# Kernel tuning notes

Hardware: AMD Instinct MI355X
Metric: run time of the kernel (lower is better)

The kernel has to match this reference:

```python
"""Hybrid interleaved decoder trunk: 4 pre-norm residual layers cycling through three causal token mixers.

Layer i uses mixer (i mod 3): 0 = chunked causal gMLP spatial gating, 1 = S5-style complex-diagonal SSM with GLU,
2 = DeepSeek-V3-style multi-head latent attention. Each mixer branch is widened Mamba-style: its single combined
input projection also emits a SiLU gate of the branch width that multiplies the branch output before the single
output projection. There is no separate channel mixer. A final RMSNorm closes the trunk.

Inputs: x (BATCH, SEQ, D_MODEL) float32, positions (BATCH, SEQ) int32, per-layer weights.
Output: (BATCH, SEQ, D_MODEL).
"""
import math
import jax, jax.numpy as jnp
from jax import lax

D_MODEL = 1024
BATCH = 4
SEQ = 4096
DEPTH = 4

N_MIXERS = 3
EXPAND = 2
D_INNER = EXPAND * D_MODEL
NORM_EPS = 1e-6

GMLP_CHUNK = 128
GMLP_GROUPS = 8

S5_GROUP = 16
S5_STATE = 64
S5_GROUPS = D_INNER // S5_GROUP
S5_DT_MIN = 1e-3
S5_DT_MAX = 1e-1

MLA_HEADS = 16
MLA_NOPE = 128
MLA_ROPE = 64
MLA_V = D_INNER // MLA_HEADS
MLA_QK_DIM = MLA_NOPE + MLA_ROPE
MLA_Q_RANK = 384
MLA_KV_RANK = 128
MLA_SCALE = MLA_QK_DIM ** -0.5
ROPE_THETA = 10000.0
ATTN_QBLOCK = 128
NEG_INF = -1e30


def _rmsnorm(x, g):
    xf = x.astype(jnp.float32)
    y = xf * lax.rsqrt(jnp.mean(xf * xf, axis=-1, keepdims=True) + NORM_EPS)
    return (y * g.astype(jnp.float32)).astype(x.dtype)


def _layernorm(x, g, b):
    xf = x.astype(jnp.float32)
    mu = jnp.mean(xf, axis=-1, keepdims=True)
    xc = xf - mu
    var = jnp.mean(xc * xc, axis=-1, keepdims=True)
    y = xc * lax.rsqrt(var + NORM_EPS) * g.astype(jnp.float32) + b.astype(jnp.float32)
    return y.astype(x.dtype)


def _rope(x, cos, sin):
    half = x.shape[-1] // 2
    x1 = x[..., :half].astype(jnp.float32)
    x2 = x[..., half:].astype(jnp.float32)
    return jnp.concatenate([x1 * cos - x2 * sin, x2 * cos + x1 * sin], axis=-1).astype(x.dtype)


def _gmlp_mixer(h, w_in, ln_g, ln_b, w_s, b_s, w_out):
    """u * (W_s LN(v) + b) per 128-position chunk, causal lower-triangular W_s per head group, SiLU-gated."""
    bsz, seq, _ = h.shape
    u, v, z = jnp.split(h @ w_in, 3, axis=-1)
    u = jax.nn.gelu(u)
    v = _layernorm(jax.nn.gelu(v), ln_g, ln_b)
    v = v.reshape(bsz, seq // GMLP_CHUNK, GMLP_CHUNK, GMLP_GROUPS, D_INNER // GMLP_GROUPS)
    causal = jnp.tril(jnp.ones((GMLP_CHUNK, GMLP_CHUNK), dtype=bool))
    w = jnp.where(causal[None], w_s, jnp.zeros((), w_s.dtype))
    s = jnp.einsum('gts,bcsgd->bctgd', w, v) + b_s.T[:, :, None]
    s = s.reshape(bsz, seq, D_INNER)
    return (u * s * jax.nn.silu(z)) @ w_out


def _s5_combine(left, right):
    a_l, b_l = left
    a_r, b_r = right
    return a_r * a_l, a_r * b_l + b_r


def _s5_mixer(h, w_in, a_re, a_im, log_step, b_re, b_im, c_re, c_im, d_skip, w_glu, b_glu, w_out):
    """Grouped MIMO complex-diagonal SSM (ZOH), associative scan over positions, Re(Cx)+Du, GLU, SiLU gate."""
    bsz, seq, _ = h.shape
    u, z = jnp.split(h @ w_in, 2, axis=-1)
    uf = u.astype(jnp.float32).reshape(bsz, seq, S5_GROUPS, S5_GROUP)
    lam = lax.complex(a_re.astype(jnp.float32), a_im.astype(jnp.float32))
    step = jnp.exp(log_step.astype(jnp.float32))[:, None]
    lam_bar = jnp.exp(lam * step)
    bmat = lax.complex(b_re.astype(jnp.float32), b_im.astype(jnp.float32))
    b_bar = ((lam_bar - 1.0) / lam)[..., None] * bmat
    bu = lax.complex(jnp.einsum('blgh,gph->lbgp', uf, jnp.real(b_bar)),
                     jnp.einsum('blgh,gph->lbgp', uf, jnp.imag(b_bar)))
    a_elems = jnp.broadcast_to(lam_bar, (seq, 1, S5_GROUPS, S5_STATE))
    _, xs = lax.associative_scan(_s5_combine, (a_elems, bu), axis=0)
    y = (jnp.einsum('lbgp,ghp->blgh', jnp.real(xs), c_re.astype(jnp.float32))
         - jnp.einsum('lbgp,ghp->blgh', jnp.imag(xs), c_im.astype(jnp.float32)))
    y = y + d_skip.astype(jnp.float32).reshape(S5_GROUPS, S5_GROUP) * uf
    y = jax.nn.gelu(y.reshape(bsz, seq, D_INNER)).astype(h.dtype)
    y = y * jax.nn.sigmoid(y @ w_glu + b_glu)
    return (y * jax.nn.silu(z)) @ w_out


def _mla_mixer(h, positions, w_in, q_norm_g, w_uq, kv_norm_g, w_ukv, w_out):
    """Multi-head latent attention: low-rank q and kv, decoupled shared rotary key, causal, SiLU-gated."""
    bsz, seq, _ = h.shape
    c_q, c_kv, k_r, z = jnp.split(
        h @ w_in, [MLA_Q_RANK, MLA_Q_RANK + MLA_KV_RANK, MLA_Q_RANK + MLA_KV_RANK + MLA_ROPE], axis=-1)
    q = (_rmsnorm(c_q, q_norm_g) @ w_uq).reshape(bsz, seq, MLA_HEADS, MLA_QK_DIM)
    q_nope, q_rope = q[..., :MLA_NOPE], q[..., MLA_NOPE:]
    kv = (_rmsnorm(c_kv, kv_norm_g) @ w_ukv).reshape(bsz, seq, MLA_HEADS, MLA_NOPE + MLA_V)
    k_nope, v = kv[..., :MLA_NOPE], kv[..., MLA_NOPE:]
    inv_freq = ROPE_THETA ** (-jnp.arange(0, MLA_ROPE, 2, dtype=jnp.float32) / MLA_ROPE)
    ang = positions.astype(jnp.float32)[..., None] * inv_freq
    cos, sin = jnp.cos(ang), jnp.sin(ang)
    q_rope = _rope(q_rope, cos[:, :, None], sin[:, :, None])
    k_r = _rope(k_r, cos, sin)
    n_blk = seq // ATTN_QBLOCK

    def to_blocks(t):
        return t.reshape(bsz, n_blk, ATTN_QBLOCK, *t.shape[2:]).swapaxes(0, 1)

    kpos = jnp.arange(seq)

    def attend(args):
        qn_b, qr_b, blk = args
        s = (jnp.einsum('bqhd,bkhd->bhqk', qn_b, k_nope)
             + jnp.einsum('bqhd,bkd->bhqk', qr_b, k_r)).astype(jnp.float32) * MLA_SCALE
        qpos = blk * ATTN_QBLOCK + jnp.arange(ATTN_QBLOCK)
        s = jnp.where(kpos[None, :] <= qpos[:, None], s, NEG_INF)
        p = jax.nn.softmax(s, axis=-1).astype(v.dtype)
        return jnp.einsum('bhqk,bkhd->bqhd', p, v)

    o = lax.map(attend, (to_blocks(q_nope), to_blocks(q_rope), jnp.arange(n_blk)))
    o = o.swapaxes(0, 1).reshape(bsz, seq, MLA_HEADS * MLA_V)
    return (o * jax.nn.silu(z)) @ w_out


def _gain(key, n):
    return 1.0 + 0.02 * jax.random.normal(key, (n,), jnp.float32)


def _normal(key, shape, scale):
    return jax.random.normal(key, shape, jnp.float32) * scale


def _gmlp_params(key, p):
    k = jax.random.split(key, 7)
    return {
        p + 'norm_g': _gain(k[0], D_MODEL),
        p + 'w_in': _normal(k[1], (D_MODEL, 3 * D_INNER), D_MODEL ** -0.5),
        p + 'ln_g': _gain(k[2], D_INNER),
        p + 'ln_b': _normal(k[3], (D_INNER,), 0.02),
        p + 'w_s': _normal(k[4], (GMLP_GROUPS, GMLP_CHUNK, GMLP_CHUNK), GMLP_CHUNK ** -0.5),
        p + 'b_s': 1.0 + _normal(k[5], (GMLP_GROUPS, GMLP_CHUNK), 0.02),
        p + 'w_out': _normal(k[6], (D_INNER, D_MODEL), D_INNER ** -0.5),
    }


def _s5_params(key, p):
    k = jax.random.split(key, 14)
    n = jnp.arange(S5_STATE, dtype=jnp.float32)
    return {
        p + 'norm_g': _gain(k[0], D_MODEL),
        p + 'w_in': _normal(k[1], (D_MODEL, 2 * D_INNER), D_MODEL ** -0.5),
        p + 'a_re': -0.5 + _normal(k[2], (S5_GROUPS, S5_STATE), 0.01),
        p + 'a_im': math.pi * n[None, :] + _normal(k[3], (S5_GROUPS, S5_STATE), 0.01),
        p + 'log_step': jax.random.uniform(k[4], (S5_GROUPS,), jnp.float32,
                                           math.log(S5_DT_MIN), math.log(S5_DT_MAX)),
        p + 'b_re': _normal(k[5], (S5_GROUPS, S5_STATE, S5_GROUP), (2 * S5_GROUP) ** -0.5),
        p + 'b_im': _normal(k[6], (S5_GROUPS, S5_STATE, S5_GROUP), (2 * S5_GROUP) ** -0.5),
        p + 'c_re': _normal(k[7], (S5_GROUPS, S5_GROUP, S5_STATE), (2 * S5_STATE) ** -0.5),
        p + 'c_im': _normal(k[8], (S5_GROUPS, S5_GROUP, S5_STATE), (2 * S5_STATE) ** -0.5),
        p + 'd_skip': _normal(k[9], (D_INNER,), 1.0),
        p + 'w_glu': _normal(k[10], (D_INNER, D_INNER), D_INNER ** -0.5),
        p + 'b_glu': _normal(k[11], (D_INNER,), 0.02),
        p + 'w_out': _normal(k[12], (D_INNER, D_MODEL), D_INNER ** -0.5),
    }


def _mla_params(key, p):
    k = jax.random.split(key, 7)
    return {
        p + 'norm_g': _gain(k[0], D_MODEL),
        p + 'w_in': _normal(k[1], (D_MODEL, MLA_Q_RANK + MLA_KV_RANK + MLA_ROPE + D_INNER), D_MODEL ** -0.5),
        p + 'q_norm_g': _gain(k[2], MLA_Q_RANK),
        p + 'w_uq': _normal(k[3], (MLA_Q_RANK, MLA_HEADS * MLA_QK_DIM), MLA_Q_RANK ** -0.5),
        p + 'kv_norm_g': _gain(k[4], MLA_KV_RANK),
        p + 'w_ukv': _normal(k[5], (MLA_KV_RANK, MLA_HEADS * (MLA_NOPE + MLA_V)), MLA_KV_RANK ** -0.5),
        p + 'w_out': _normal(k[6], (MLA_HEADS * MLA_V, D_MODEL), D_INNER ** -0.5),
    }


def setup_inputs(seed: int = 0) -> dict:
    key = jax.random.key(seed)
    keys = jax.random.split(key, DEPTH + 4)
    x = jax.random.normal(keys[0], (BATCH, SEQ, D_MODEL), jnp.float32)
    offset = jax.random.randint(keys[1], (BATCH, 1), 0, 1024, dtype=jnp.int32)
    positions = offset + jnp.arange(SEQ, dtype=jnp.int32)[None, :]
    inputs = {'x': x, 'positions': positions}
    makers = (_gmlp_params, _s5_params, _mla_params)
    for i in range(DEPTH):
        inputs.update(makers[i % N_MIXERS](keys[2 + i], 'l%d_' % i))
    inputs['final_norm_g'] = _gain(keys[2 + DEPTH], D_MODEL)
    return inputs


def reference(x, positions,
              l0_norm_g, l0_w_in, l0_ln_g, l0_ln_b, l0_w_s, l0_b_s, l0_w_out,
              l1_norm_g, l1_w_in, l1_a_re, l1_a_im, l1_log_step, l1_b_re, l1_b_im, l1_c_re, l1_c_im,
              l1_d_skip, l1_w_glu, l1_b_glu, l1_w_out,
              l2_norm_g, l2_w_in, l2_q_norm_g, l2_w_uq, l2_kv_norm_g, l2_w_ukv, l2_w_out,
              l3_norm_g, l3_w_in, l3_ln_g, l3_ln_b, l3_w_s, l3_b_s, l3_w_out,
              final_norm_g):
    layer_params = (
        (l0_norm_g, (l0_w_in, l0_ln_g, l0_ln_b, l0_w_s, l0_b_s, l0_w_out)),
        (l1_norm_g, (l1_w_in, l1_a_re, l1_a_im, l1_log_step, l1_b_re, l1_b_im, l1_c_re, l1_c_im,
                     l1_d_skip, l1_w_glu, l1_b_glu, l1_w_out)),
        (l2_norm_g, (l2_w_in, l2_q_norm_g, l2_w_uq, l2_kv_norm_g, l2_w_ukv, l2_w_out)),
        (l3_norm_g, (l3_w_in, l3_ln_g, l3_ln_b, l3_w_s, l3_b_s, l3_w_out)),
    )
    h = x
    for i in range(DEPTH):
        norm_g, p = layer_params[i]
        hn = _rmsnorm(h, norm_g)
        kind = i % N_MIXERS
        if kind == 0:
            y = _gmlp_mixer(hn, *p)
        elif kind == 1:
            y = _s5_mixer(hn, *p)
        else:
            y = _mla_mixer(hn, positions, *p)
        h = h + y
    return _rmsnorm(h, final_norm_g)
```

## Files before the change

### kernel.hip

```cpp
#include <hip/hip_runtime.h>
#include <hip/hip_cooperative_groups.h>
#include <stdint.h>
#include <stdio.h>
namespace cg = cooperative_groups;

typedef unsigned short bf16_t;
typedef __attribute__((ext_vector_type(8))) short bf16x8;
typedef __attribute__((ext_vector_type(16))) float f32x16;
typedef __attribute__((ext_vector_type(4))) unsigned u32x4;

#define DI_ __device__ __forceinline__
#define MFMA32(a, b, c) __builtin_amdgcn_mfma_f32_32x32x16_bf16((a), (b), (c), 0, 0, 0)

constexpr int T_TOK = 16384;
constexpr int DM = 1024;
constexpr int DIN = 2048;
constexpr int SEQ = 4096;
constexpr int LDS_STRIDE = 72;
constexpr int TILE_E = 128 * LDS_STRIDE;
constexpr int NT = 512;
constexpr int SMEM_MAIN = 2 * 512 * LDS_STRIDE * 2;
constexpr int SMEM_BYTES = SMEM_MAIN + 2048 + 16;
constexpr size_t BAR_OFF = 62ull << 20;
constexpr size_t MiB = 1ull << 20;
// ... 284 lines not shown
    const bf16_t* bn = g.Bt + k1 * 64;
    const int toffa = lrow * ldan + gc, toffb = lrow * g.ldb + gc;
    bf16_t* Sn = smem + (k1 & 1) * STAGE;
    const bf16_t* Sc = smem + (kt & 1) * STAGE;
#pragma unroll
    for (int ks = 0; ks < 2; ++ks) {
      if (more) {
#pragma unroll
        for (int q = 0; q < PPK; ++q) {
          const int j = ks * PPK + q;
          if (j < ACH)
            __builtin_amdgcn_global_load_lds((const unsigned*)(an + (size_t)j * 64 * ldan + toffa), (unsigned*)(Sn + (j * NT + tid) * 8), 16, 0, 0);
          else if (j < NPC)
            __builtin_amdgcn_global_load_lds((const unsigned*)(bn + (size_t)(j - ACH) * 64 * g.ldb + toffb), (unsigned*)(Sn + ATILE + ((j - ACH) * NT + tid) * 8), 16, 0, 0);
        }
      }
      const int ko = ks ? koff1 : koff0;
      bf16x8 a[MT], b[NQ];
#pragma unroll
      for (int mt = 0; mt < MT; ++mt) a[mt] = *(const bf16x8*)(Sc + abase + mt * 1024 + ko);
#pragma unroll
      for (int nq = 0; nq < NQ; ++nq) b[nq] = *(const bf16x8*)(Sc + bbase + nq * 1024 + ko);
#pragma unroll
      for (int mt = 0; mt < MT; ++mt)
#pragma unroll
        for (int nq = 0; nq < NQ; ++nq) acc[mt][nq] = MFMA16(a[mt], b[nq], acc[mt][nq]);
      __builtin_amdgcn_sched_barrier(0);
    }
    __syncthreads();
  }
}

template <int ROWS> DI_ bf16_t* wave_stage(bf16_t* smem, int w) { return smem + w * ROWS * LDS_STRIDE; }
DI_ void stage_sync() { asm volatile("s_waitcnt lgkmcnt(0)" ::: "memory"); __builtin_amdgcn_wave_barrier(); }
template <int ROWS, int COLS> DI_ void stage_flush(const bf16_t* st, bf16_t* out, size_t ld, int lane) {
  constexpr int CPR = COLS / 8, RPI = 64 / CPR;
  stage_sync();
#pragma unroll 4
  for (int it = 0; it < ROWS / RPI; ++it) {
    const int row = it * RPI + lane / CPR, ch = lane % CPR;
    const uint4 v = *(const uint4*)(st + row * LDS_STRIDE + ch * 8);
    *(uint4*)(out + (size_t)row * ld + ch * 8) = v;
  }
  stage_sync();
}

template <int ROWS, int COLS> DI_ void stage_load(bf16_t* st, const bf16_t* in, size_t ld, int lane) {
  constexpr int CPR = COLS / 8, RPI = 64 / CPR;
#pragma unroll 4
  for (int it = 0; it < ROWS / RPI; ++it) {
    const int row = it * RPI + lane / CPR, ch = lane % CPR;
    const uint4 v = *(const uint4*)(in + (size_t)row * ld + ch * 8);
    *(uint4*)(st + row * LDS_STRIDE + ch * 8) = v;
  }
  stage_sync();
}
template <int ROWS, class F> DI_ void stage_rowstats(const bf16_t* st, int lane, F f) {
  stage_sync();
#pragma unroll 2
  for (int it = 0; it < ROWS / 8; ++it) {
    const int row = it * 8 + (lane >> 3), ch = lane & 7;
    const uint4 v = *(const uint4*)(st + row * LDS_STRIDE + ch * 8);
    const unsigned u[4] = {v.x, v.y, v.z, v.w};
    float s1 = 0.f, s2 = 0.f;
#pragma unroll
    for (int j = 0; j < 4; ++j) {
      const float a = __uint_as_float(u[j] << 16), b = __uint_as_float(u[j] & 0xffff0000u);
      s1 += a + b; s2 += a * a + b * b;
    }
    s1 += __shfl_xor(s1, 1); s2 += __shfl_xor(s2, 1);
    s1 += __shfl_xor(s1, 2); s2 += __shfl_xor(s2, 2);
    s1 += __shfl_xor(s1, 4); s2 += __shfl_xor(s2, 4);
    if (ch == 0) f(row, s1, s2);
  }
}

#define TILE_IDS() int tid_ = threadIdx.x; asm volatile("" : "+v"(tid_)); const int tid = tid_, lane = tid & 63, w = tid >> 6, r = lane & 31, hf = lane >> 5; (void)tid; (void)w; (void)r; (void)hf;
#define CFG_A() constexpr int WM = 2, WN = 4, MI = 4, NI = 2; const int wm = w / WN, wn = w % WN; (void)wm; (void)wn;
#define CFG_B() constexpr int WM = 4, WN = 2, MI = 2, NI = 2; const int wm = w / WN, wn = w % WN; (void)wm; (void)wn;
#define CFG_A16() constexpr int WM = 2, WN = 4, MT = 8, NQ = 4; const int wm = w / WN, wn = w % WN, r16 = lane & 15, quad = lane >> 4; (void)wm; (void)wn; (void)r16; (void)quad;
#define CFG_B16() constexpr int WM = 4, WN = 2, MT = 4, NQ = 4; const int wm = w / WN, wn = w % WN, r16 = lane & 15, quad = lane >> 4; (void)wm; (void)wn; (void)r16; (void)quad;
#define CFG_C() constexpr int WM = 2, WN = 4, MI = 2, NI = 2; const int wm = w / WN, wn = w % WN; (void)wm; (void)wn;

DI_ void rownorm_phase(const float* src, bf16_t* dst) {
  const int lane = threadIdx.x & 63;
  const int gw = blockIdx.x * 8 + (threadIdx.x >> 6), nw = gridDim.x * 8;
  for (int rr = gw; rr < T_TOK; rr += nw) {
    const int row = (gridDim.x == 256) ? ((((rr >> 3) & 7) + 8 * (rr >> 11)) << 8) + (((rr >> 6) & 31) << 3) + (rr & 7) : rr;
    const float4* s4 = (const float4*)(src + (size_t)row * DM);
    float4 v[4]; float ss = 0.f;
#pragma unroll
    for (int i = 0; i < 4; ++i) { v[i] = s4[lane + i * 64]; ss += v[i].x * v[i].x + v[i].y * v[i].y + v[i].z * v[i].z + v[i].w * v[i].w; }
    ss = red64(ss);
    const float rs = rsqrtf(ss * (1.f / 1024.f) + 1e-6f);
#pragma unroll
    for (int i = 0; i < 4; ++i) {
      uint2 o; o.x = pack2(v[i].x * rs, v[i].y * rs); o.y = pack2(v[i].z * rs, v[i].w * rs);
      *(uint2*)(dst + (size_t)row * DM + (lane + i * 64) * 4) = o;
    }
  }
}

DI_ void finalnorm_phase(float* h, const float* gain) {
  const int lane = threadIdx.x & 63;
  const int gw = blockIdx.x * 8 + (threadIdx.x >> 6), nw = gridDim.x * 8;
  for (int rr = gw; rr < T_TOK; rr += nw) {
    const int row = (gridDim.x == 256) ? ((((rr >> 3) & 7) + 8 * (rr >> 11)) << 8) + (((rr >> 6) & 31) << 3) + (rr & 7) : rr;
    float4* s4 = (float4*)(h + (size_t)row * DM);
    const float4* g4 = (const float4*)gain;
    float4 v[4]; float ss = 0.f;
#pragma unroll
    for (int i = 0; i < 4; ++i) { v[i] = s4[lane + i * 64]; ss += v[i].x * v[i].x + v[i].y * v[i].y + v[i].z * v[i].z + v[i].w * v[i].w; }
    ss = red64(ss);
    const float rs = rsqrtf(ss * (1.f / 1024.f) + 1e-6f);
#pragma unroll
    for (int i = 0; i < 4; ++i) {
      float4 g = g4[lane + i * 64];
      float4 o; o.x = v[i].x * rs * g.x; o.y = v[i].y * rs * g.y; o.z = v[i].z * rs * g.z; o.w = v[i].w * rs * g.w;
      s4[lane + i * 64] = o;
    }
  }
}

enum { MAP_IDENT = 0, MAP_GMLP = 1, MAP_MLA = 2, MAP_UV = 3 };
template <int MAP> DI_ int colmap(int n) {
  if (MAP == MAP_IDENT) return n;
  if (MAP == MAP_GMLP) {
    if (n < 4096) { int wt = n >> 6, rr = n & 63; int ch = wt * 32 + (rr & 31); return (rr < 32) ? ch : 4096 + ch; }
    return 2048 + (n - 4096);
  }
  if (MAP == MAP_MLA) { if (n < 576) return n; if (n < 640 || n >= 2688) return -1; return n - 64; }
    return (n >> 7) * 256 + 128 + (n & 127);
}
template <int MAP> DI_ void convT_phase(const float* src, int K, int Nsrc, int Ndst, const float* gain, bf16_t* dst, float* tile) {
  const int tx = threadIdx.x & 63, ty = threadIdx.x >> 6;
  const int nkb = K >> 7, ntiles = nkb * (Ndst >> 6);
  for (int t = blockIdx.x; t < ntiles; t += gridDim.x) {
    const int kb = t % nkb, nb = t / nkb, k0 = kb * 128, n0 = nb * 64;
    const int sc = colmap<MAP>(n0 + tx);
    __syncthreads();
#pragma unroll
    for (int q = 0; q < 16; ++q) {
      const int kk = ty + q * 8;
      float v = (sc >= 0) ? src[(size_t)(k0 + kk) * Nsrc + sc] : 0.f;
      if (gain) v *= gain[k0 + kk];
      tile[kk * 65 + tx] = v;
    }
    __syncthreads();
#pragma unroll
    for (int q = 0; q < 8; ++q) {
      const int nn = ty + q * 8;
      const unsigned o = pack2(tile[(2 * tx) * 65 + nn], tile[(2 * tx + 1) * 65 + nn]);
      *(unsigned*)(dst + (size_t)(n0 + nn) * K + k0 + 2 * tx) = o;
    }
  }
}

DI_ void gmlp_in_phase(const bf16_t* HB, const bf16_t* WinT, bf16_t* UZ, bf16_t* VgT, float* vstat, bf16_t* smem) {
  TILE_IDS(); CFG_A16();
  for (int t = blockIdx.x; t < 64 * 24; t += gridDim.x) {
    const int q_ = t >> 3, mt_ = (t & 7) + 8 * (q_ & 7), nt = 4 * (q_ >> 5) + ((q_ >> 3) & 3);
    GemmArgs g{HB + (size_t)mt_ * 256 * DM, DM, nullptr, 0, 1 << 30, WinT + (size_t)nt * 256 * DM, DM, 16};
    f32x4 acc[MT][NQ];
    gemm_mainloop16<WM, WN, MT, NQ>(g, smem, acc);
    const int cb = nt * 4 + wn;
    bf16_t* st = wave_stage<128>(smem, w);
    if (cb < 64) {
#pragma unroll
      for (int mt = 0; mt < MT; ++mt)
#pragma unroll
        for (int nq = 0; nq < 2; ++nq)
#pragma unroll
          for (int j = 0; j < 4; ++j)
            st[(mt * 16 + quad * 4 + j) * LDS_STRIDE + nq * 16 + r16] = f2bf(geluf_(acc[mt][nq][j]) * siluf_(acc[mt][nq + 2][j]));
      stage_flush<128, 32>(st, UZ + (size_t)(mt_ * 256 + wm * 128) * DIN + cb * 32, DIN, lane);
    } else {
      const int cbv = cb - 64;
#pragma unroll
      for (int mt = 0; mt < MT; ++mt)
#pragma unroll
        for (int nq = 0; nq < NQ; ++nq) {
          const int d = cbv * 64 + nq * 16 + r16;
          const float v0 = geluf_(acc[mt][nq][0]), v1 = geluf_(acc[mt][nq][1]), v2 = geluf_(acc[mt][nq][2]), v3 = geluf_(acc[mt][nq][3]);
          uint2 o; o.x = pack2(v0, v1); o.y = pack2(v2, v3);
          *(uint2*)(VgT + ((size_t)(mt_ * 2 + wm) * DIN + d) * 128 + mt * 16 + quad * 4) = o;
          bf16_t* sp = st + (mt * 16 + quad * 4) * LDS_STRIDE + nq * 16 + r16;
          sp[0] = (bf16_t)(o.x & 0xffffu); sp[LDS_STRIDE] = (bf16_t)(o.x >> 16);
          sp[2 * LDS_STRIDE] = (bf16_t)(o.y & 0xffffu); sp[3 * LDS_STRIDE] = (bf16_t)(o.y >> 16);
        }
      const int rowg = mt_ * 256 + wm * 128;
      stage_rowstats<128>(st, lane, [&](int row, float s1, float s2) {
        float2 o; o.x = s1; o.y = s2;
        *(float2*)(vstat + ((size_t)(rowg + row) * 32 + cbv) * 2) = o;
      });
      stage_sync();
    }
  }
}

DI_ void gmlp_gate_phase(const float* w_s, const float* b_s, const float* ln_g, const float* ln_b,
                         const bf16_t* VgT, const float* vstat, bf16_t* UZ, bf16_t* smem) {
  TILE_IDS(); CFG_C();
// ... 142 lines not shown
      const int tau = e >> 8, ho = (e >> 4) & 15, hi = e & 15;
      float acc = 0.f;
      for (int pp = 0; pp < 64; ++pp) {
        const float cr = cc_re[ho * 64 + pp], ci = cc_im[ho * 64 + pp];
        const float lr = lp_re[tau * 64 + pp], li = lp_im[tau * 64 + pp];
        const float dr = cr * lr - ci * li, di = cr * li + ci * lr;
        acc += dr * bb_re[pp * 16 + hi] - di * bb_im[pp * 16 + hi];
      }
      if (tau == 0 && ho == hi) acc += d_skip[g * 16 + ho];
      Kt[e] = acc;
    }
    __syncthreads();
    for (int e = half * 32768 + tid; e < (half + 1) * 32768; e += NT) {
      const int n = e >> 8, k = e & 255, t = n >> 4, ho = n & 15, sx = k >> 4, hi = k & 15;
      const float v = (sx <= t) ? Kt[((t - sx) * 16 + ho) * 16 + hi] : 0.f;
      YgT[((size_t)g * 256 + n) * 384 + k] = f2bf(v);
    }
    for (int e = half * 8192 + tid; e < (half + 1) * 8192; e += NT) {
      const int n = e >> 6, pp = e & 63, t = n >> 4, ho = n & 15;
      const float cr = cc_re[ho * 64 + pp], ci = cc_im[ho * 64 + pp];
      const float lr = lp_re[(t + 1) * 64 + pp], li = lp_im[(t + 1) * 64 + pp];
      YgT[((size_t)g * 256 + n) * 384 + 256 + pp] = f2bf(cr * lr - ci * li);
      YgT[((size_t)g * 256 + n) * 384 + 320 + pp] = f2bf(-(cr * li + ci * lr));
    }
    for (int e = half * 8192 + tid; e < (half + 1) * 8192; e += NT) {
      const int pp = e >> 8, k = e & 255, j = k >> 4, hh = k & 15;
      const float lr = lp_re[(15 - j) * 64 + pp], li = lp_im[(15 - j) * 64 + pp];
      const float br = bb_re[pp * 16 + hh], bi = bb_im[pp * 16 + hh];
      WgT[((size_t)g * 128 + pp) * 256 + k] = f2bf(lr * br - li * bi);
      WgT[((size_t)g * 128 + 64 + pp) * 256 + k] = f2bf(lr * bi + li * br);
    }
    if (tid < 64) { lamL[g * 128 + tid] = lp_re[16 * 64 + tid]; lamL[g * 128 + 64 + tid] = lp_im[16 * 64 + tid]; }
  }
}

DI_ void s5_inu_phase(const bf16_t* HB, const bf16_t* WinT, bf16_t* Uc, bf16_t* smem) {
  TILE_IDS(); CFG_A16();
  for (int t = blockIdx.x; t < 64 * 8; t += gridDim.x) {
    const int mt_ = (t & 7) + 8 * (t >> 6), nt = (t >> 3) & 7;
    GemmArgs g{HB + (size_t)mt_ * 256 * DM, DM, nullptr, 0, 1 << 30, WinT + (size_t)nt * 256 * DM, DM, 16};
    f32x4 acc[MT][NQ];
    gemm_mainloop16<WM, WN, MT, NQ>(g, smem, acc);
    {
      bf16_t* st = smem + w * (128 * LDS_STRIDE);
#pragma unroll
      for (int mt = 0; mt < MT; ++mt)
#pragma unroll
        for (int nq = 0; nq < NQ; ++nq)
#pragma unroll
          for (int j = 0; j < 4; ++j) {
            const int rl = mt * 16 + quad * 4 + j, cl = nq * 16 + r16;
            st[((cl >> 4) * 8 + (rl >> 4)) * 256 + (rl & 15) * 16 + (cl & 15)] = f2bf(acc[mt][nq][j]);
          }
      stage_sync();
      const int g0 = (nt * 256 + wn * 64) >> 4, n0 = (mt_ * 256 + wm * 128) >> 4;
#pragma unroll 4
      for (int it = 0; it < 16; ++it) {
        const int blk = it * 2 + (lane >> 5), gl = blk >> 3, nl = blk & 7;
        const uint4 v = *(const uint4*)(st + blk * 256 + (lane & 31) * 8);
        *(uint4*)(Uc + ((size_t)(g0 + gl) * 1024 + n0 + nl) * 256 + (lane & 31) * 8) = v;
      }
      stage_sync();
    }
  }
}
DI_ void s5_inz_phase(const bf16_t* HB, const bf16_t* WinTz, bf16_t* Z, bf16_t* smem) {
  TILE_IDS(); CFG_A16();
  for (int t = blockIdx.x; t < 64 * 8; t += gridDim.x) {
    const int mt_ = (t & 7) + 8 * (t >> 6), nt = (t >> 3) & 7;
    GemmArgs g{HB + (size_t)mt_ * 256 * DM, DM, nullptr, 0, 1 << 30, WinTz + (size_t)nt * 256 * DM, DM, 16};
    f32x4 acc[MT][NQ];
    gemm_mainloop16<WM, WN, MT, NQ>(g, smem, acc);
    bf16_t* st = wave_stage<128>(smem, w);
#pragma unroll
    for (int mt = 0; mt < MT; ++mt)
#pragma unroll
      for (int nq = 0; nq < NQ; ++nq)
#pragma unroll
        for (int j = 0; j < 4; ++j)
          st[(mt * 16 + quad * 4 + j) * LDS_STRIDE + nq * 16 + r16] = f2bf(siluf_(acc[mt][nq][j]));
    stage_flush<128, 64>(st, Z + (size_t)(mt_ * 256 + wm * 128) * DIN + nt * 256 + wn * 64, DIN, lane);
  }
}
DI_ void s5_ygemm_tile(int gi, int mt_, const bf16_t* Uc, const bf16_t* Sx, const bf16_t* YgT, bf16_t* Y, bf16_t* smem);
DI_ void s5_sgemm_phase(const bf16_t* Uc, const bf16_t* WgT, const float* lamL, bf16_t* Sx, const bf16_t* YgT, bf16_t* Y, bf16_t* smem) {
  TILE_IDS(); CFG_B16();
  float* Sl = (float*)smem;
  float* xch = Sl + 256 * 129;
  for (int t = blockIdx.x; t < 128 * 4; t += gridDim.x) {
    const int xq = t & 7, kq = t >> 3;
    const int gi = xq * 16 + (kq >> 2), mt_ = kq & 3;
    GemmArgs g{Uc + ((size_t)gi * 1024 + mt_ * 256) * 256, 256, nullptr, 0, 1 << 30, WgT + (size_t)gi * 128 * 256, 256, 4};
    f32x4 acc[MT][NQ];
    gemm_mainloop16<WM, WN, MT, NQ>(g, smem, acc);
#pragma unroll
    for (int mt = 0; mt < MT; ++mt)
#pragma unroll
      for (int nq = 0; nq < NQ; ++nq)
#pragma unroll
        for (int j = 0; j < 4; ++j)
          Sl[(wm * 64 + mt * 16 + quad * 4 + j) * 129 + wn * 64 + nq * 16 + r16] = acc[mt][nq][j];
    __syncthreads();
    {
      const int pp = tid & 63, seg = tid >> 6;
      const float lr = lamL[gi * 128 + pp], li = lamL[gi * 128 + 64 + pp];
      const float* sp = Sl + (seg * 32) * 129 + pp;
      float xr = 0.f, xi = 0.f;
#pragma unroll 8
      for (int c = 0; c < 32; ++c) { const float sr = sp[c * 129], si = sp[c * 129 + 64]; const float tt = lr * xr - li * xi + sr; xi = lr * xi + li * xr + si; xr = tt; }
      xch[seg * 128 + pp] = xr; xch[seg * 128 + 64 + pp] = xi;
      __syncthreads();
      float ar = lr, ai = li;
#pragma unroll
      for (int q = 0; q < 5; ++q) { const float tt = ar * ar - ai * ai; ai = 2.f * ar * ai; ar = tt; }
      xr = 0.f; xi = 0.f;
      for (int s2 = 0; s2 < seg; ++s2) { const float tt = ar * xr - ai * xi + xch[s2 * 128 + pp]; xi = ar * xi + ai * xr + xch[s2 * 128 + 64 + pp]; xr = tt; }
      bf16_t* base = Sx + ((size_t)(mt_ * 256 + seg * 32) * 128 + gi) * 128 + pp;
#pragma unroll 8
      for (int c = 0; c < 32; ++c) {
        base[(size_t)c * 16384] = f2bf(xr); base[(size_t)c * 16384 + 64] = f2bf(xi);
        const float sr = sp[c * 129], si = sp[c * 129 + 64];
        const float tt = lr * xr - li * xi + sr; xi = lr * xi + li * xr + si; xr = tt;
      }
    }
    asm volatile("s_waitcnt vmcnt(0)" ::: "memory");
    s5_ygemm_tile(gi, mt_, Uc, Sx, YgT, Y, smem);
  }
}
DI_ void s5_scan_phase(bf16_t* Sx, const float* lamL, float* sm) {
  int tid_ = threadIdx.x; asm volatile("" : "+v"(tid_)); const int tid = tid_;
  const int pp = tid & 63, seg = tid >> 6;
  for (int item = blockIdx.x; item < 512; item += gridDim.x) {
    const int b = item >> 7, g = item & 127;
    const float lr = lamL[g * 128 + pp], li = lamL[g * 128 + 64 + pp];
    bf16_t* base = Sx + ((size_t)(b * 256 + seg * 32) * 128 + g) * 128 + pp;
    float xr = 0.f, xi = 0.f;
    for (int c0 = 0; c0 < 32; c0 += 8) {
      float sr[8], si[8];
#pragma unroll
      for (int c = 0; c < 8; ++c) { sr[c] = bf2f(base[(size_t)(c0 + c) * 16384]); si[c] = bf2f(base[(size_t)(c0 + c) * 16384 + 64]); }
#pragma unroll
      for (int c = 0; c < 8; ++c) { const float t = lr * xr - li * xi + sr[c]; xi = lr * xi + li * xr + si[c]; xr = t; }
    }
    __syncthreads();
    sm[seg * 128 + pp] = xr; sm[seg * 128 + 64 + pp] = xi;
    __syncthreads();
    float ar = lr, ai = li;
#pragma unroll
    for (int q = 0; q < 5; ++q) { const float t = ar * ar - ai * ai; ai = 2.f * ar * ai; ar = t; }
    xr = 0.f; xi = 0.f;
    for (int s2 = 0; s2 < seg; ++s2) { const float t = ar * xr - ai * xi + sm[s2 * 128 + pp]; xi = ar * xi + ai * xr + sm[s2 * 128 + 64 + pp]; xr = t; }
    for (int c0 = 0; c0 < 32; c0 += 8) {
      float sr[8], si[8];
#pragma unroll
      for (int c = 0; c < 8; ++c) { sr[c] = bf2f(base[(size_t)(c0 + c) * 16384]); si[c] = bf2f(base[(size_t)(c0 + c) * 16384 + 64]); }
#pragma unroll
      for (int c = 0; c < 8; ++c) {
        base[(size_t)(c0 + c) * 16384] = f2bf(xr); base[(size_t)(c0 + c) * 16384 + 64] = f2bf(xi);
        const float t = lr * xr - li * xi + sr[c]; xi = lr * xi + li * xr + si[c]; xr = t;
      }
    }
  }
}
DI_ void s5_ygemm_tile(int gi, int mt_, const bf16_t* Uc, const bf16_t* Sx, const bf16_t* YgT, bf16_t* Y, bf16_t* smem) {
  TILE_IDS(); CFG_A16();
  GemmArgs g{Uc + ((size_t)gi * 1024 + mt_ * 256) * 256, 256, Sx + ((size_t)mt_ * 256 * 128 + gi) * 128, 16384, 4,
             YgT + (size_t)gi * 256 * 384, 384, 6};
  f32x4 acc[MT][NQ];
  gemm_mainloop16<WM, WN, MT, NQ>(g, smem, acc);
#pragma unroll
  for (int mt = 0; mt < MT; ++mt)
#pragma unroll
    for (int nq = 0; nq < NQ; ++nq)
#pragma unroll
      for (int j = 0; j < 4; ++j) {
        const int row = mt_ * 256 + wm * 128 + mt * 16 + quad * 4 + j;
        Y[((size_t)row * 16 + wn * 4 + nq) * DIN + gi * 16 + r16] = f2bf(geluf_(acc[mt][nq][j]));
      }
}
DI_ void s5_glu_phase(const bf16_t* HB, const bf16_t* WinTz, const bf16_t* Y, const bf16_t* WgluT, const float* b_glu, bf16_t* Z, bf16_t* smem) {
  TILE_IDS(); CFG_A16();
  for (int t = blockIdx.x; t < 64 * 8; t += gridDim.x) {
    const int mt_ = (t & 7) + 8 * (t >> 6), nt = (t >> 3) & 7;
    f32x4 acc[MT][NQ];
    {
      GemmArgs gz{HB + (size_t)mt_ * 256 * DM, DM, nullptr, 0, 1 << 30, WinTz + (size_t)nt * 256 * DM, DM, 16};
      gemm_mainloop16<WM, WN, MT, NQ>(gz, smem, acc);
      bf16_t* stz = wave_stage<128>(smem, w);
#pragma unroll
      for (int mt = 0; mt < MT; ++mt)
#pragma unroll
        for (int nq = 0; nq < NQ; ++nq)
#pragma unroll
          for (int j = 0; j < 4; ++j)
            stz[(mt * 16 + quad * 4 + j) * LDS_STRIDE + nq * 16 + r16] = f2bf(siluf_(acc[mt][nq][j]));
      stage_flush<128, 64>(stz, Z + (size_t)(mt_ * 256 + wm * 128) * DIN + nt * 256 + wn * 64, DIN, lane);
    }
    GemmArgs g{Y + (size_t)mt_ * 256 * DIN, DIN, nullptr, 0, 1 << 30, WgluT + (size_t)nt * 256 * DIN, DIN, 32};
    gemm_mainloop16<WM, WN, MT, NQ>(g, smem, acc);
    {
      bf16_t* stY = smem + w * (128 * LDS_STRIDE);
      bf16_t* stZ = stY + 64 * LDS_STRIDE;
      const float* bgp = b_glu + nt * 256 + wn * 64 + r16;
      const float bg0 = bgp[0], bg1 = bgp[16], bg2 = bgp[32], bg3 = bgp[48];
#pragma unroll
      for (int h2 = 0; h2 < 2; ++h2) {
        const size_t off = (size_t)(mt_ * 256 + wm * 128 + h2 * 64) * DIN + nt * 256 + wn * 64;
        stage_load<64, 64>(stY, Y + off, DIN, lane);
        stage_load<64, 64>(stZ, Z + off, DIN, lane);
#pragma unroll
        for (int m2 = 0; m2 < 4; ++m2)
#pragma unroll
          for (int nq = 0; nq < NQ; ++nq)
#pragma unroll
            for (int j = 0; j < 4; ++j) {
              const int idx = (m2 * 16 + quad * 4 + j) * LDS_STRIDE + nq * 16 + r16;
              const float yv = bf2f(stY[idx]);
              stZ[idx] = f2bf(yv * sigmoidf_(acc[h2 * 4 + m2][nq][j] + (nq == 0 ? bg0 : nq == 1 ? bg1 : nq == 2 ? bg2 : bg3)) * bf2f(stZ[idx]));
            }
        stage_flush<64, 64>(stZ, Z + off, DIN, lane);
      }
    }
  }
}

DI_ void mla_wq_phase(const float* w_uq, const float* w_ukv, const float* gq, const float* gkv, bf16_t* WqT, float* sm) {
  int tid_ = threadIdx.x; asm volatile("" : "+v"(tid_)); const int tid = tid_;
  float* As = sm;
  float* Bs = sm + 32 * 129;
  float* Os = Bs + 128 * 129;
  for (int item = blockIdx.x; item < 16 * 12; item += gridDim.x) {
    const int h = item / 12, c0 = (item % 12) * 32;
    __syncthreads();
#pragma unroll
    for (int q = 0; q < 2; ++q) {
      const int e = tid + q * NT, ci = e >> 5, d4 = e & 31;
      const float4 v = *(const float4*)(w_uq + (size_t)(c0 + ci) * 3072 + h * 192 + d4 * 4);
      float* p_ = As + ci * 129 + d4 * 4; p_[0] = v.x; p_[1] = v.y; p_[2] = v.z; p_[3] = v.w;
    }
#pragma unroll
    for (int q = 0; q < 8; ++q) {
      const int e = tid + q * NT, rr = e >> 5, d4 = e & 31;
      const float4 v = *(const float4*)(w_ukv + (size_t)rr * 4096 + h * 256 + d4 * 4);
      float* p_ = Bs + rr * 129 + d4 * 4; p_[0] = v.x; p_[1] = v.y; p_[2] = v.z; p_[3] = v.w;
    }
    __syncthreads();
    {
      const int rr = tid & 127, cg = tid >> 7;
      float acc[8];
#pragma unroll
      for (int j = 0; j < 8; ++j) acc[j] = 0.f;
      for (int d = 0; d < 128; ++d) {
        const float bv = Bs[rr * 129 + d];
#pragma unroll
        for (int j = 0; j < 8; ++j) acc[j] += As[(cg + 4 * j) * 129 + d] * bv;
      }
      const float gk = gkv[rr];
#pragma unroll
      for (int j = 0; j < 8; ++j) Os[rr * 33 + cg + 4 * j] = acc[j] * gk * gq[c0 + cg + 4 * j];
    }
    __syncthreads();
// ... 416 lines not shown
  convT_phase<MAP_GMLP>(p.in[base + 1], 1024, 6144, 6144, p.in[base + 0], (bf16_t*)(ws + W_OFF), (float*)smem);
  convT_phase<MAP_IDENT>(p.in[base + 6], 2048, 1024, 1024, nullptr, (bf16_t*)(ws + W_OFF + 12 * MiB), (float*)smem);
  rownorm_phase(hsrc, (bf16_t*)(ws + HB_OFF));
}

__global__ void __launch_bounds__(512, 2) mega_kernel(Params p, int ph_lo, int ph_hi) {
  extern __shared__ __attribute__((aligned(16))) unsigned char smem_raw[];
  bf16_t* smem = (bf16_t*)smem_raw;
  cg::grid_group grid = cg::this_grid();
  volatile LAS unsigned* xbst = (volatile LAS unsigned*)(smem_raw + SMEM_MAIN + 2048);
  if (threadIdx.x == 0) { xbst[0] = 0u; xbst[1] = 0u; }
  __syncthreads();
  XcdBarrier xb = xcd_barrier_post((unsigned*)(p.ws + BAR_OFF), xbst);
  if (ph_lo < 0) grid.sync();
#define WSP(T, off) ((T*)(p.ws + (size_t)(off)))
#define HB WSP(bf16_t, HB_OFF)
#define B1 WSP(bf16_t, B1_OFF)
#define B2 WSP(bf16_t, B2_OFF)
#define B3 WSP(bf16_t, B3_OFF)
#define gWin WSP(bf16_t, W_OFF)
#define gWout WSP(bf16_t, W_OFF + 12 * MiB)
#define sWin WSP(bf16_t, W_OFF)
#define sWg WSP(bf16_t, 8 * MiB)
#define sYg WSP(bf16_t, 16 * MiB)
#define sWglu WSP(bf16_t, 40 * MiB)
#define sWout WSP(bf16_t, 48 * MiB)
#define sLam WSP(float, 52 * MiB)
#define mWin WSP(bf16_t, W_OFF)
#define mWq WSP(bf16_t, 6 * MiB)
#define mWuv WSP(bf16_t, 9 * MiB)
#define mWout WSP(bf16_t, 10 * MiB)
#define mCq WSP(bf16_t, 14 * MiB)
#define mCkv WSP(float, 26 * MiB)
#define mKc WSP(bf16_t, 34 * MiB)
#define mKcT WSP(bf16_t, 40 * MiB)
#define mQssq WSP(float, 44 * MiB)
#define mCos WSP(float, 45 * MiB)
#define mSin WSP(float, 47 * MiB)
#define mQp B1
#define mZ WSP(bf16_t, 192 * MiB)
#define h (p.out)

#ifndef ONLY
#define ONLY -1
#endif
#ifndef OLO
#define OLO 0
#define OHI 99
#endif
#ifndef EXCL
#define EXCL -1
#endif
#define PH(n) if ((ONLY < 0 || ONLY == n) && (n >= OLO && n <= OHI) && n != EXCL && ph_lo <= n && n < ph_hi)
#define SY(n) if (ph_lo <= n && n + 1 < ph_hi) xcd_barrier(xb);
  PH(0) {
    gmlp_pre(p, 2, p.in[0], smem);
  }
  SY(0)
  PH(1) {
    gmlp_in_phase(HB, gWin, B1, B2, (float*)B3, smem);
  }
  SY(1)
  PH(2) {
    gmlp_gate_phase(p.in[6], p.in[7], p.in[4], p.in[5], B2, (const float*)B3, B1, smem);
  }
  SY(2)
  PH(3) {
    out_phase(B1, gWout, p.in[0], h, smem);
  }
  SY(3)
  PH(4) {
    convT_phase<MAP_IDENT>(p.in[10], 1024, 4096, 4096, p.in[9], sWin, (float*)smem);
        convT_phase<MAP_IDENT>(p.in[19], 2048, 2048, 2048, nullptr, sWglu, (float*)smem);
        convT_phase<MAP_IDENT>(p.in[21], 2048, 1024, 1024, nullptr, sWout, (float*)smem);
        ssm_pre_phase(p, (float*)smem, sWg, sYg, sLam);
        rownorm_phase(h, HB);
  }
  SY(4)
  PH(5) {
    s5_inu_phase(HB, sWin, B1, smem);
  }
  SY(5)
  PH(6) {
    s5_sgemm_phase(B1, sWg, sLam, B3, sYg, B2, smem);
  }
  SY(6)
  PH(10) {
    s5_glu_phase(HB, sWin + (size_t)2048 * DM, B2, sWglu, p.in[20], B1, smem);
  }
  SY(10)
  PH(11) {
    out_phase(B1, sWout, h, h, smem);
  }
  SY(11)
  PH(12) {
    convT_phase<MAP_MLA>(p.in[23], 1024, 2624, 2816, p.in[22], mWin, (float*)smem);
        convT_phase<MAP_UV>(p.in[27], 128, 4096, 2048, p.in[26], mWuv, (float*)smem);
        convT_phase<MAP_IDENT>(p.in[28], 2048, 1024, 1024, nullptr, mWout, (float*)smem);
        mla_wq_phase(p.in[25], p.in[27], p.in[24], p.in[26], mWq, (float*)smem);
        rope_table_phase((const int*)p.in[1], mCos, mSin);
        rownorm_phase(h, HB);
  }
  SY(12)
  PH(13) {
    mla_in_phase(HB, mWin, mCq, mQssq, mCkv, mKc, mZ, mCos, mSin, smem);
  }
  SY(13)
  PH(14) {
    mla_q_phase(mCq, mQssq, mWq, mQp, mCos, mSin, mCkv, mKc, mKcT, smem);
  }
  SY(14)
  PH(15) {
    mla_attn_phase(mQp, mKc, mKcT, mWuv, mZ, smem);
  }
  SY(15)
  PH(17) {
    out_phase(mZ, mWout, h, h, smem);
  }
  SY(17)
  PH(18) {
    gmlp_pre(p, 29, h, smem);
  }
  SY(18)
  PH(19) {
    gmlp_in_phase(HB, gWin, B1, B2, (float*)B3, smem);
  }
  SY(19)
  PH(20) {
    gmlp_gate_phase(p.in[33], p.in[34], p.in[31], p.in[32], B2, (const float*)B3, B1, smem);
  }
  SY(20)
  PH(21) {
    out_phase(B1, gWout, h, h, smem);
  }
  SY(21)
  PH(22) {
    finalnorm_phase(h, p.in[36]);
  }
  SY(22)
}

extern "C" void kernel_launch(void* const* d_in, const int* in_sizes, int n_in, void* d_out, int out_size, void* d_ws, size_t ws_size,
                              hipStream_t stream) {
  static int grid_blocks = 0;
  if (!grid_blocks) {
    int dev = 0, cus = 0, per_cu = 0;
    hipGetDevice(&dev);
    hipDeviceGetAttribute(&cus, hipDeviceAttributeMultiprocessorCount, dev);
    hipFuncSetAttribute((const void*)mega_kernel, hipFuncAttributeMaxDynamicSharedMemorySize, SMEM_BYTES);
    hipOccupancyMaxActiveBlocksPerMultiprocessor(&per_cu, (const void*)mega_kernel, NT, SMEM_BYTES);
    if (per_cu > 1) per_cu = 1;
    if (per_cu < 1) per_cu = 1;
    grid_blocks = cus * per_cu;
  }
  Params p{};
  for (int i = 0; i < 37 && i < n_in; ++i) p.in[i] = (const float*)d_in[i];
  p.out = (float*)d_out;
  p.ws = (unsigned char*)d_ws;
  hipMemsetAsync((unsigned char*)d_ws + BAR_OFF, 0, XCD_BAR_WORDS * 4, stream);
  int lo = 0, hi = NPHASE;
  void* args[] = {&p, &lo, &hi};
  hipError_t e = hipLaunchCooperativeKernel((const void*)mega_kernel, dim3(grid_blocks), dim3(NT), args, SMEM_BYTES, stream);
  if (e != hipSuccess) fprintf(stderr, "cooperative launch failed: %s (grid %d)\n", hipGetErrorString(e), grid_blocks);
}
```

Baseline: 2.179 ms.

## Split S5 state GEMM and output GEMM into separate phases; batch row norms

The S5 output GEMM tile was previously fused into the state-GEMM loop right after each chunk's local scan. It now runs as its own grid phase behind an extra grid barrier, and the state-GEMM loop uses a simpler tile ordering. Separately, the rownorm and finalnorm phases now process four rows per warp per iteration, issuing all loads before the reductions, and the final-norm gain is hoisted out of the loop. The split costs one more grid-wide sync but lets each phase schedule its tiles independently. The row batching aims to raise memory-level parallelism in the bandwidth-bound norm passes.

```diff
diff --git a/kernel.hip b/kernel.hip
--- a/kernel.hip
+++ b/kernel.hip
@@ -390,21 +390,41 @@
 #define CFG_B16() constexpr int WM = 4, WN = 2, MT = 4, NQ = 4; const int wm = w / WN, wn = w % WN, r16 = lane & 15, quad = lane >> 4; (void)wm; (void)wn; (void)r16; (void)quad;
 #define CFG_C() constexpr int WM = 2, WN = 4, MI = 2, NI = 2; const int wm = w / WN, wn = w % WN; (void)wm; (void)wn;
 
+DI_ int norm_row_map(int rr) {
+  return (gridDim.x == 256) ? ((((rr >> 3) & 7) + 8 * (rr >> 11)) << 8) + (((rr >> 6) & 31) << 3) + (rr & 7) : rr;
+}
 DI_ void rownorm_phase(const float* src, bf16_t* dst) {
   const int lane = threadIdx.x & 63;
   const int gw = blockIdx.x * 8 + (threadIdx.x >> 6), nw = gridDim.x * 8;
-  for (int rr = gw; rr < T_TOK; rr += nw) {
-    const int row = (gridDim.x == 256) ? ((((rr >> 3) & 7) + 8 * (rr >> 11)) << 8) + (((rr >> 6) & 31) << 3) + (rr & 7) : rr;
-    const float4* s4 = (const float4*)(src + (size_t)row * DM);
-    float4 v[4]; float ss = 0.f;
-#pragma unroll
-    for (int i = 0; i < 4; ++i) { v[i] = s4[lane + i * 64]; ss += v[i].x * v[i].x + v[i].y * v[i].y + v[i].z * v[i].z + v[i].w * v[i].w; }
-    ss = red64(ss);
-    const float rs = rsqrtf(ss * (1.f / 1024.f) + 1e-6f);
-#pragma unroll
-    for (int i = 0; i < 4; ++i) {
-      uint2 o; o.x = pack2(v[i].x * rs, v[i].y * rs); o.y = pack2(v[i].z * rs, v[i].w * rs);
-      *(uint2*)(dst + (size_t)row * DM + (lane + i * 64) * 4) = o;
+  for (int rr0 = gw; rr0 < T_TOK; rr0 += 4 * nw) {
+    int row[4]; bool ok[4]; float4 v[4][4]; float ss[4];
+#pragma unroll
+    for (int k = 0; k < 4; ++k) { const int rr = rr0 + k * nw; ok[k] = rr < T_TOK; row[k] = norm_row_map(ok[k] ? rr : rr0); }
+#pragma unroll
+    for (int k = 0; k < 4; ++k) {
+      const float4* s4 = (const float4*)(src + (size_t)row[k] * DM);
+#pragma unroll
+      for (int i = 0; i < 4; ++i) v[k][i] = s4[lane + i * 64];
+    }
+#pragma unroll
+    for (int k = 0; k < 4; ++k) {
+      float a_ = 0.f;
+#pragma unroll
+      for (int i = 0; i < 4; ++i) a_ += v[k][i].x * v[k][i].x + v[k][i].y * v[k][i].y + v[k][i].z * v[k][i].z + v[k][i].w * v[k][i].w;
+      ss[k] = a_;
+    }
+#pragma unroll
+    for (int k = 0; k < 4; ++k) ss[k] = red64(ss[k]);
+#pragma unroll
+    for (int k = 0; k < 4; ++k) {
+      if (ok[k]) {
+        const float rs = rsqrtf(ss[k] * (1.f / 1024.f) + 1e-6f);
+#pragma unroll
+        for (int i = 0; i < 4; ++i) {
+          uint2 o; o.x = pack2(v[k][i].x * rs, v[k][i].y * rs); o.y = pack2(v[k][i].z * rs, v[k][i].w * rs);
+          *(uint2*)(dst + (size_t)row[k] * DM + (lane + i * 64) * 4) = o;
+        }
+      }
     }
   }
 }
@@ -412,20 +432,40 @@
 DI_ void finalnorm_phase(float* h, const float* gain) {
   const int lane = threadIdx.x & 63;
   const int gw = blockIdx.x * 8 + (threadIdx.x >> 6), nw = gridDim.x * 8;
-  for (int rr = gw; rr < T_TOK; rr += nw) {
-    const int row = (gridDim.x == 256) ? ((((rr >> 3) & 7) + 8 * (rr >> 11)) << 8) + (((rr >> 6) & 31) << 3) + (rr & 7) : rr;
-    float4* s4 = (float4*)(h + (size_t)row * DM);
-    const float4* g4 = (const float4*)gain;
-    float4 v[4]; float ss = 0.f;
-#pragma unroll
-    for (int i = 0; i < 4; ++i) { v[i] = s4[lane + i * 64]; ss += v[i].x * v[i].x + v[i].y * v[i].y + v[i].z * v[i].z + v[i].w * v[i].w; }
-    ss = red64(ss);
-    const float rs = rsqrtf(ss * (1.f / 1024.f) + 1e-6f);
-#pragma unroll
-    for (int i = 0; i < 4; ++i) {
-      float4 g = g4[lane + i * 64];
-      float4 o; o.x = v[i].x * rs * g.x; o.y = v[i].y * rs * g.y; o.z = v[i].z * rs * g.z; o.w = v[i].w * rs * g.w;
-      s4[lane + i * 64] = o;
+  const float4* g4 = (const float4*)gain;
+  float4 gv[4];
+#pragma unroll
+  for (int i = 0; i < 4; ++i) gv[i] = g4[lane + i * 64];
+  for (int rr0 = gw; rr0 < T_TOK; rr0 += 4 * nw) {
+    int row[4]; bool ok[4]; float4 v[4][4]; float ss[4];
+#pragma unroll
+    for (int k = 0; k < 4; ++k) { const int rr = rr0 + k * nw; ok[k] = rr < T_TOK; row[k] = norm_row_map(ok[k] ? rr : rr0); }
+#pragma unroll
+    for (int k = 0; k < 4; ++k) {
+      const float4* s4 = (const float4*)(h + (size_t)row[k] * DM);
+#pragma unroll
+      for (int i = 0; i < 4; ++i) v[k][i] = s4[lane + i * 64];
+    }
+#pragma unroll
+    for (int k = 0; k < 4; ++k) {
+      float a_ = 0.f;
+#pragma unroll
+      for (int i = 0; i < 4; ++i) a_ += v[k][i].x * v[k][i].x + v[k][i].y * v[k][i].y + v[k][i].z * v[k][i].z + v[k][i].w * v[k][i].w;
+      ss[k] = a_;
+    }
+#pragma unroll
+    for (int k = 0; k < 4; ++k) ss[k] = red64(ss[k]);
+#pragma unroll
+    for (int k = 0; k < 4; ++k) {
+      if (ok[k]) {
+        const float rs = rsqrtf(ss[k] * (1.f / 1024.f) + 1e-6f);
+        float4* o4 = (float4*)(h + (size_t)row[k] * DM);
+#pragma unroll
+        for (int i = 0; i < 4; ++i) {
+          float4 o; o.x = v[k][i].x * rs * gv[i].x; o.y = v[k][i].y * rs * gv[i].y; o.z = v[k][i].z * rs * gv[i].z; o.w = v[k][i].w * rs * gv[i].w;
+          o4[lane + i * 64] = o;
+        }
+      }
     }
   }
 }
@@ -734,14 +774,12 @@
     stage_flush<128, 64>(st, Z + (size_t)(mt_ * 256 + wm * 128) * DIN + nt * 256 + wn * 64, DIN, lane);
   }
 }
-DI_ void s5_ygemm_tile(int gi, int mt_, const bf16_t* Uc, const bf16_t* Sx, const bf16_t* YgT, bf16_t* Y, bf16_t* smem);
-DI_ void s5_sgemm_phase(const bf16_t* Uc, const bf16_t* WgT, const float* lamL, bf16_t* Sx, const bf16_t* YgT, bf16_t* Y, bf16_t* smem) {
+DI_ void s5_sgemm_phase(const bf16_t* Uc, const bf16_t* WgT, const float* lamL, bf16_t* Sx, bf16_t* smem) {
   TILE_IDS(); CFG_B16();
   float* Sl = (float*)smem;
   float* xch = Sl + 256 * 129;
   for (int t = blockIdx.x; t < 128 * 4; t += gridDim.x) {
-    const int xq = t & 7, kq = t >> 3;
-    const int gi = xq * 16 + (kq >> 2), mt_ = kq & 3;
+    const int gi = t >> 2, mt_ = t & 3;
     GemmArgs g{Uc + ((size_t)gi * 1024 + mt_ * 256) * 256, 256, nullptr, 0, 1 << 30, WgT + (size_t)gi * 128 * 256, 256, 4};
     f32x4 acc[MT][NQ];
     gemm_mainloop16<WM, WN, MT, NQ>(g, smem, acc);
@@ -775,8 +813,6 @@
         const float tt = lr * xr - li * xi + sr; xi = lr * xi + li * xr + si; xr = tt;
       }
     }
-    asm volatile("s_waitcnt vmcnt(0)" ::: "memory");
-    s5_ygemm_tile(gi, mt_, Uc, Sx, YgT, Y, smem);
   }
 }
 DI_ void s5_scan_phase(bf16_t* Sx, const float* lamL, float* sm) {
@@ -814,21 +850,25 @@
     }
   }
 }
-DI_ void s5_ygemm_tile(int gi, int mt_, const bf16_t* Uc, const bf16_t* Sx, const bf16_t* YgT, bf16_t* Y, bf16_t* smem) {
+DI_ void s5_ygemm_phase(const bf16_t* Uc, const bf16_t* Sx, const bf16_t* YgT, bf16_t* Y, bf16_t* smem) {
   TILE_IDS(); CFG_A16();
-  GemmArgs g{Uc + ((size_t)gi * 1024 + mt_ * 256) * 256, 256, Sx + ((size_t)mt_ * 256 * 128 + gi) * 128, 16384, 4,
-             YgT + (size_t)gi * 256 * 384, 384, 6};
-  f32x4 acc[MT][NQ];
-  gemm_mainloop16<WM, WN, MT, NQ>(g, smem, acc);
-#pragma unroll
-  for (int mt = 0; mt < MT; ++mt)
-#pragma unroll
-    for (int nq = 0; nq < NQ; ++nq)
-#pragma unroll
-      for (int j = 0; j < 4; ++j) {
-        const int row = mt_ * 256 + wm * 128 + mt * 16 + quad * 4 + j;
-        Y[((size_t)row * 16 + wn * 4 + nq) * DIN + gi * 16 + r16] = f2bf(geluf_(acc[mt][nq][j]));
-      }
+  for (int t = blockIdx.x; t < 128 * 4; t += gridDim.x) {
+    const int xq = t & 7, kq = t >> 3;
+    const int gi = xq * 16 + (kq >> 2), mt_ = kq & 3;
+    GemmArgs g{Uc + ((size_t)gi * 1024 + mt_ * 256) * 256, 256, Sx + ((size_t)mt_ * 256 * 128 + gi) * 128, 16384, 4,
+               YgT + (size_t)gi * 256 * 384, 384, 6};
+    f32x4 acc[MT][NQ];
+    gemm_mainloop16<WM, WN, MT, NQ>(g, smem, acc);
+#pragma unroll
+    for (int mt = 0; mt < MT; ++mt)
+#pragma unroll
+      for (int nq = 0; nq < NQ; ++nq)
+#pragma unroll
+        for (int j = 0; j < 4; ++j) {
+          const int row = mt_ * 256 + wm * 128 + mt * 16 + quad * 4 + j;
+          Y[((size_t)row * 16 + wn * 4 + nq) * DIN + gi * 16 + r16] = f2bf(geluf_(acc[mt][nq][j]));
+        }
+  }
 }
 DI_ void s5_glu_phase(const bf16_t* HB, const bf16_t* WinTz, const bf16_t* Y, const bf16_t* WgluT, const float* b_glu, bf16_t* Z, bf16_t* smem) {
   TILE_IDS(); CFG_A16();
@@ -1411,9 +1451,13 @@
   }
   SY(5)
   PH(6) {
-    s5_sgemm_phase(B1, sWg, sLam, B3, sYg, B2, smem);
+    s5_sgemm_phase(B1, sWg, sLam, B3, smem);
   }
   SY(6)
+  PH(8) {
+    s5_ygemm_phase(B1, B3, sYg, B2, smem);
+  }
+  SY(8)
   PH(10) {
     s5_glu_phase(HB, sWin + (size_t)2048 * DM, B2, sWglu, p.in[20], B1, smem);
   }
```

Result: no change. 2.176 ms (-0.2%).
